# Performance work log

Hardware: AMD Instinct MI355X
Metric: run time of the kernel (lower is better)

The kernel has to match this reference:

```python
import math
import jax, jax.numpy as jnp
from jax import lax

D_MODEL = 1024
BATCH = 32
SEQ = 256
DEPTH = 2
DEC_BATCH = 2
DEC_SEQ = 2048
PAST_LEN = 512

GRID_W = 64
Q_BLOCK = 128
ROPE_THETA = 10000.0
EPS = 1e-6

MLA_HEADS = 8
MLA_NOPE = 64
MLA_ROPE = 32
MLA_V = 64
MLA_Q_LORA = 256
MLA_KV_LORA = 128
MLA_WIDTH = MLA_HEADS * MLA_V
MLA_SCALE = (MLA_NOPE + MLA_ROPE) ** -0.5
DIFF_HEADS = 4
DIFF_HEAD_DIM = 64
DIFF_V = 2 * DIFF_HEAD_DIM
DIFF_WIDTH = DIFF_HEADS * DIFF_V
DIFF_SCALE = DIFF_HEAD_DIM ** -0.5
GQA_HEADS = 8
GQA_KV_HEADS = 2
GQA_HEAD_DIM = 64
GQA_GROUP = GQA_HEADS // GQA_KV_HEADS
GQA_WIDTH = GQA_HEADS * GQA_HEAD_DIM
GQA_SCALE = GQA_HEAD_DIM ** -0.5
SSM_WIDTH = 512
SSM_GROUP = 16
SSM_GROUPS = SSM_WIDTH // SSM_GROUP
SSM_STATE = 64
SSM_DT_MIN = 1e-3
SSM_DT_MAX = 1e-1

N_BRANCH = 4
BRANCH_WIDTH = 512
IN_SPLITS = (MLA_Q_LORA, MLA_KV_LORA, MLA_ROPE,
             DIFF_HEADS * 2 * DIFF_HEAD_DIM, DIFF_HEADS * 2 * DIFF_HEAD_DIM, DIFF_HEADS * DIFF_V,
             GQA_HEADS * GQA_HEAD_DIM, GQA_KV_HEADS * GQA_HEAD_DIM, GQA_KV_HEADS * GQA_HEAD_DIM,
             SSM_WIDTH,
             N_BRANCH * BRANCH_WIDTH,
             N_BRANCH * D_MODEL)
D_IN = sum(IN_SPLITS)


def _rms_norm(x, g):
    xf = x.astype(jnp.float32)
    y = xf * lax.rsqrt(jnp.mean(xf * xf, axis=-1, keepdims=True) + EPS)
    return (y * g.astype(jnp.float32)).astype(x.dtype)


def _modulate(x, g, shift, scale):
    return _rms_norm(x, g) * (1.0 + scale) + shift


def _rope_tables(n_tok, rot_dim):
    rows = n_tok // GRID_W
    row = jnp.repeat(jnp.arange(rows, dtype=jnp.float32), GRID_W)
    col = jnp.tile(jnp.arange(GRID_W, dtype=jnp.float32), rows)
    quarter = rot_dim // 4
    inv = ROPE_THETA ** (-jnp.arange(quarter, dtype=jnp.float32) / quarter)
    ang = jnp.concatenate([row[:, None] * inv, col[:, None] * inv], axis=-1)
    return jnp.cos(ang), jnp.sin(ang)


def _apply_rope(x, cos, sin):
    half = x.shape[-1] // 2
    xf = x.astype(jnp.float32)
    x1, x2 = xf[..., :half], xf[..., half:]
    c, s = cos[:, None, :], sin[:, None, :]
    return jnp.concatenate([x1 * c - x2 * s, x1 * s + x2 * c], axis=-1).astype(x.dtype)


def _sweep_query_blocks(fn, qs):
    b, t = qs[0].shape[0], qs[0].shape[1]
    nb = t // Q_BLOCK
    blocked = tuple(jnp.moveaxis(q.reshape((b, nb, Q_BLOCK) + q.shape[2:]), 1, 0) for q in qs)
    out = lax.map(lambda a: fn(*a), blocked)
    out = jnp.moveaxis(out, 0, 1)
    return out.reshape((b, t) + out.shape[3:])


def _softmax_attn(q, k, v, scale):
    s = jnp.einsum('bqhgd,bshd->bhgqs', q, k).astype(jnp.float32) * scale
    p = jax.nn.softmax(s, axis=-1)
    return jnp.einsum('bhgqs,bshe->bqhge', p.astype(v.dtype), v)


def _lin_combine(left, right):
    a1, b1 = left
    a2, b2 = right
    return a2 * a1, a2 * b1 + b2


def _ssm_direction(u, s0, a_re, a_im, log_dt, b_re, b_im, c_re, c_im):
    f32 = jnp.float32
    lam = lax.complex(a_re.astype(f32), a_im.astype(f32))
    dt = jnp.exp(log_dt.astype(f32))[:, None]
    abar = jnp.exp(lam * dt)
    bbar = ((abar - 1.0) / lam)[..., None] * lax.complex(b_re.astype(f32), b_im.astype(f32))
    cmat = lax.complex(c_re.astype(f32), c_im.astype(f32))
    bu = jnp.einsum('btgn,gpn->btgp', u.astype(jnp.complex64), bbar)
    if s0 is not None:
        bu = bu.at[:, 0].add(abar * s0)
    a = jnp.broadcast_to(abar, bu.shape)
    _, hs = lax.associative_scan(_lin_combine, (a, bu), axis=1)
    y = jnp.real(jnp.einsum('btgp,gnp->btgn', hs, cmat))
    return y, hs[:, -1]


def _mixer(h, p, lam_init, rope, ctx):
    b, t, _ = h.shape
    points, acc = [], 0
    for width in IN_SPLITS[:-1]:
        acc += width
        points.append(acc)
    (q_a, kv_a, k_pe, dq, dk, dv, gq, gk, gv, u, gate_in, merge_in) = jnp.split(h @ p['w_in'], points, axis=-1)
    latent = ctx is not None

    q = (_rms_norm(q_a, p['mla_q_norm']) @ p['w_mla_q_b']).reshape(b, t, MLA_HEADS, MLA_NOPE + MLA_ROPE)
    q_nope, q_pe = q[..., :MLA_NOPE], q[..., MLA_NOPE:]
    c_kv = _rms_norm(kv_a, p['mla_kv_norm'])
    k_pe = k_pe[:, :, None, :]
    if latent:
        q_pe = _apply_rope(q_pe, *rope['mla'])
        ckv_all = jnp.concatenate([ctx['mla_ckv'], c_kv], axis=1)
        kpe_all = jnp.concatenate([ctx['mla_krope'][:, :, None, :], _apply_rope(k_pe, *rope['mla'])], axis=1)
    else:
        ckv_all, kpe_all = c_kv, k_pe
    s_len = ckv_all.shape[1]
    kv = (ckv_all @ p['w_mla_kv_b']).reshape(b, s_len, MLA_HEADS, MLA_NOPE + MLA_V)
    k_a = jnp.concatenate([kv[..., :MLA_NOPE], jnp.broadcast_to(kpe_all, (b, s_len, MLA_HEADS, MLA_ROPE))], axis=-1)
    v_a = kv[..., MLA_NOPE:]
    q_full = jnp.concatenate([q_nope, q_pe], axis=-1)[:, :, :, None, :]
    o_a = _sweep_query_blocks(lambda qb: _softmax_attn(qb, k_a, v_a, MLA_SCALE), (q_full,)).reshape(b, t, MLA_WIDTH)

    dq = dq.reshape(b, t, DIFF_HEADS * 2, DIFF_HEAD_DIM)
    dk = dk.reshape(b, t, DIFF_HEADS * 2, DIFF_HEAD_DIM)
    dv = dv.reshape(b, t, DIFF_HEADS, DIFF_V)
    if latent:
        dq = _apply_rope(dq, *rope['diff'])
        dk_all = jnp.concatenate([ctx['diff_k'], _apply_rope(dk, *rope['diff']).reshape(b, t, DIFF_HEADS, 2, DIFF_HEAD_DIM)], axis=1)
        dv_all = jnp.concatenate([ctx['diff_v'], dv], axis=1)
    else:
        dk_all, dv_all = dk.reshape(b, t, DIFF_HEADS, 2, DIFF_HEAD_DIM), dv
    dq = dq.reshape(b, t, DIFF_HEADS, 2, DIFF_HEAD_DIM)
    f32 = jnp.float32
    lam = (jnp.exp(jnp.sum(p['diff_lq1'].astype(f32) * p['diff_lk1'].astype(f32)))
           - jnp.exp(jnp.sum(p['diff_lq2'].astype(f32) * p['diff_lk2'].astype(f32))) + lam_init)

    def diff_block(qb):
        s = jnp.einsum('bqhmd,bshmd->bhmqs', qb, dk_all).astype(f32) * DIFF_SCALE
        pr = jax.nn.softmax(s, axis=-1)
        w = pr[:, :, 0] - lam * pr[:, :, 1]
        return jnp.einsum('bhqs,bshe->bqhe', w.astype(dv_all.dtype), dv_all)

    o_b = _sweep_query_blocks(diff_block, (dq,))
    o_b = (_rms_norm(o_b, p['diff_subln']) * (1.0 - lam_init)).reshape(b, t, DIFF_WIDTH)

    gq = _rms_norm(gq.reshape(b, t, GQA_HEADS, GQA_HEAD_DIM), p['gqa_q_norm'])
    gk = _rms_norm(gk.reshape(b, t, GQA_KV_HEADS, GQA_HEAD_DIM), p['gqa_k_norm'])
    gv = gv.reshape(b, t, GQA_KV_HEADS, GQA_HEAD_DIM)
    if latent:
        gq = _apply_rope(gq, *rope['gqa'])
        gk_all = jnp.concatenate([ctx['gqa_k'], _apply_rope(gk, *rope['gqa'])], axis=1)
        gv_all = jnp.concatenate([ctx['gqa_v'], gv], axis=1)
    else:
        gk_all, gv_all = gk, gv
    gq5 = gq.reshape(b, t, GQA_KV_HEADS, GQA_GROUP, GQA_HEAD_DIM)
    o_c = _sweep_query_blocks(lambda qb: _softmax_attn(qb, gk_all, gv_all, GQA_SCALE), (gq5,)).reshape(b, t, GQA_WIDTH)

    uf = u.astype(f32)
    ug = uf.reshape(b, t, SSM_GROUPS, SSM_GROUP)
    if latent:
        st = ctx['ssm'].astype(f32)
        s0_f = lax.complex(st[:, 0, ..., 0], st[:, 0, ..., 1])
        s0_b = lax.complex(st[:, 1, ..., 0], st[:, 1, ..., 1])
    else:
        s0_f = s0_b = None
    y_f, hf_last = _ssm_direction(ug, s0_f, p['ssm_a_re'][0], p['ssm_a_im'][0], p['ssm_log_dt'][0],
                                  p['ssm_b_re'][0], p['ssm_b_im'][0], p['ssm_c_re'][0], p['ssm_c_im'][0])
    y_b, hb_last = _ssm_direction(jnp.flip(ug, axis=1), s0_b, p['ssm_a_re'][1], p['ssm_a_im'][1], p['ssm_log_dt'][1],
                                  p['ssm_b_re'][1], p['ssm_b_im'][1], p['ssm_c_re'][1], p['ssm_c_im'][1])
    y = (y_f + jnp.flip(y_b, axis=1)).reshape(b, t, SSM_WIDTH) + p['ssm_d'].astype(f32) * uf
    y = jax.nn.gelu(y).astype(h.dtype)
    o_d = y * jax.nn.sigmoid(y @ p['ssm_glu_w'] + p['ssm_glu_b'])

    br = jnp.stack([o_a, o_b, o_c, o_d], axis=2) * jax.nn.silu(gate_in.reshape(b, t, N_BRANCH, BRANCH_WIDTH))
    br = jnp.einsum('btnw,nwd->btnd', br, p['w_branch_out'])
    merged = jnp.sum(jax.nn.sigmoid(merge_in.reshape(b, t, N_BRANCH, D_MODEL)) * br, axis=2)
    out = merged @ p['w_out']
    if latent:
        return out, None
    ssm_state = jnp.stack([hf_last, hb_last], axis=1)
    side = (c_kv, k_pe[:, :, 0, :], dk_all, dv_all, gk_all, gv_all,
            jnp.stack([jnp.real(ssm_state), jnp.imag(ssm_state)], axis=-1))
    return out, side


def setup_inputs(seed: int = 0) -> dict:
    key = jax.random.key(seed)
    ks = iter(jax.random.split(key, 64))
    f32 = jnp.float32

    def nrm(shape, s=1.0):
        return jax.random.normal(next(ks), shape, f32) * s

    hw = (DEPTH, 2, SSM_GROUPS, SSM_STATE)
    return {
        'x_prompt': nrm((BATCH, SEQ, D_MODEL)),
# ... rest of the reference not shown
```

## Files before the change

### kernel.hip

```cpp
#include <hip/hip_runtime.h>
#include <hip/hip_cooperative_groups.h>
#include <cstdint>
#include <cstdio>
#include <utility>
namespace cg = cooperative_groups;
template <class F, int... I> __device__ __forceinline__ void static_for_(F&& f, std::integer_sequence<int, I...>) { (f(std::integral_constant<int, I>{}), ...); }
template <int N, class F> __device__ __forceinline__ void static_for(F&& f) { static_for_(f, std::make_integer_sequence<int, N>{}); }

#ifndef ONE_LAUNCH
#define ONE_LAUNCH 1
#endif

#define LAS __attribute__((address_space(3)))
typedef _Float16 half_t;
typedef _Float16 half8 __attribute__((ext_vector_type(8)));
typedef _Float16 half4 __attribute__((ext_vector_type(4)));
typedef _Float16 half2v __attribute__((ext_vector_type(2)));
typedef float f32x4 __attribute__((ext_vector_type(4)));
typedef float f32x16 __attribute__((ext_vector_type(16)));
typedef short v4i16_t __attribute__((ext_vector_type(4)));
typedef unsigned u32x2 __attribute__((ext_vector_type(2)));

constexpr int DM = 1024, NPT = 8192, NLT = 4096, NTOK = NPT + NLT, NKEY = 8192 + 2 * 2560;
constexpr int LSEQ = 2048, PSEQ = 256, LKEYS = 2560, PAST = 512;
constexpr int D_IN = 9376, NW1 = 9472;
constexpr int P1COLS = 3328;
constexpr int P1W = 3392;
constexpr int SGW = 2112, HP = 1088, KVP = 1088, YP = 576, MGP = 1088, QAP = 832;
constexpr int WINP = 1088, WOUTP = 1088, WBRP = 576, WGLUP = 576, WQBP = 320, WKVBP = 320;
constexpr float EPS = 1e-6f;
constexpr float LOG2E = 1.4426950408889634f;
constexpr int C_QA = 0, C_KVA = 256, C_KPE = 384, C_DQ = 512, C_DK = 1024, C_DV = 1536, C_GQ = 2048, C_GK = 2560, C_GV = 2688, C_U = 2816;
constexpr size_t O_Y = 0, O_CKV = 12582912, O_KROPE = 14680064, O_DK = 15204352, O_DV = 23592960, O_GK = 31981568, O_GV = 34078720, O_ST = 36175872;

constexpr size_t al256(size_t x) { return (x + 255) & ~(size_t)255; }
constexpr size_t WS_CTRL = 0;
constexpr size_t WS_MOD = 65536;
constexpr size_t WS_LAM = WS_MOD + al256(2 * 3 * 3072 * 4);
constexpr size_t WS_ROPE64 = WS_LAM + 256;
constexpr size_t WS_ROPE32 = WS_ROPE64 + 2048 * 32 * 2 * 4;
constexpr size_t WS_ABAR = WS_ROPE32 + 2048 * 16 * 2 * 4;
constexpr size_t WS_BM = WS_ABAR + 128 * 64 * 2 * 4;
constexpr size_t WS_BSC = WS_BM + 128 * 128 * 16 * 2;
constexpr size_t WS_CM = WS_BSC + 512;
constexpr size_t WS_WIN = WS_CM + 128 * 16 * 128 * 2;
constexpr size_t WS_WQB = WS_WIN + (size_t)2 * NW1 * WINP * 2;
constexpr size_t WS_WKVB = WS_WQB + (size_t)2 * 768 * WQBP * 2;
constexpr size_t WS_WGLU = WS_WKVB + (size_t)2 * 1024 * WKVBP * 2;
constexpr size_t WS_WBR = WS_WGLU + (size_t)2 * 512 * WGLUP * 2;
constexpr size_t WS_WOUT = WS_WBR + (size_t)2 * 4 * 1024 * WBRP * 2;
constexpr size_t WS_H = WS_WOUT + (size_t)2 * 1024 * WOUTP * 2;
constexpr size_t WS_SG = WS_H + (size_t)NTOK * HP * 2;
constexpr size_t WS_P1 = WS_SG + (size_t)NTOK * SGW * 2;
constexpr size_t WS_QA = WS_P1 + (size_t)NKEY * P1W * 2;
constexpr size_t WS_KVA = WS_QA + (size_t)NTOK * QAP * 2;
constexpr size_t WS_Y = WS_KVA + (size_t)NKEY * KVP * 2;
constexpr size_t WS_HEND = WS_Y + (size_t)NTOK * YP * 2;
constexpr size_t WS_A256 = WS_HEND + (size_t)16 * 64 * 64 * 2 * 4;
constexpr size_t WS_END = WS_A256 + (size_t)128 * 64 * 2 * 4;
constexpr int BROP = 4160;
constexpr size_t WS_BRO = WS_P1;
constexpr size_t WS_MG = WS_BRO + (size_t)NTOK * BROP * 2;
static_assert(WS_MG + (size_t)NTOK * MGP * 2 <= WS_Y, "BRO + MG must fit in the dead P1|QA|KVA region");

constexpr int LDS_BYTES = 147456;
constexpr int NTHR = 512;

struct Params {
  const float* in[39];
  float* out;
  char* ws;
};
enum { I_XP = 0, I_XS, I_CCKV, I_CKROPE, I_CDK, I_CDV, I_CGK, I_CGV, I_STATE, I_C, I_CCTX, I_NORMG, I_WMOD, I_BMOD, I_WIN, I_QNORM, I_WQB, I_KVNORM, I_WKVB,
       I_LQ1, I_LK1, I_LQ2, I_LK2, I_SUBLN, I_GQN, I_GKN, I_ARE, I_AIM, I_LOGDT, I_BRE, I_BIM, I_CRE, I_CIM, I_SSMD, I_GLUW, I_GLUB, I_WBR, I_WOUT, I_FNORM };

__device__ __forceinline__ float wave_sum(float v) {
#pragma unroll
  for (int o = 1; o < 64; o <<= 1) v += __shfl_xor(v, o);
  return v;
}
__device__ __forceinline__ float sigmoidf_(float x) { return __builtin_amdgcn_rcpf(1.0f + __builtin_amdgcn_exp2f(-1.4426950408889634f * x)); }
__device__ __forceinline__ float siluf_(float x) { return x * __builtin_amdgcn_rcpf(1.0f + __builtin_amdgcn_exp2f(-1.4426950408889634f * x)); }
__device__ __forceinline__ float gelu_tanh(float x) {
  const float z = 0.7978845608028654f * (x + 0.044715f * x * x * x);
  const float e = __expf(2.0f * z);
  const float th = 1.0f - 2.0f / (e + 1.0f);
  return 0.5f * x * (1.0f + th);
}
__device__ __forceinline__ half4 to_half4(f32x4 v) { half4 h; h[0] = (half_t)v[0]; h[1] = (half_t)v[1]; h[2] = (half_t)v[2]; h[3] = (half_t)v[3]; return h; }
__device__ __forceinline__ f32x4 to_f32x4(half4 h) { f32x4 v; v[0] = (float)h[0]; v[1] = (float)h[1]; v[2] = (float)h[2]; v[3] = (float)h[3]; return v; }
__device__ __forceinline__ int tile_keyrow(int rt) {
  if (rt < 32) return rt * 256;
  const int j = rt - 32; return 8192 + (j >> 3) * LKEYS + PAST + (j & 7) * 256;
}
__device__ __forceinline__ int tok_keyrow(int t) {
  if (t < NPT) return t;
  const int j = t - NPT; return 8192 + (j >> 11) * LKEYS + PAST + (j & 2047);
}
__device__ __forceinline__ int tok_modrow(int t) { return t < NPT ? 0 : 1 + ((t - NPT) >> 11); }
__device__ __forceinline__ float swap_add(float v) {
  auto rr = __builtin_amdgcn_permlane32_swap(__float_as_uint(v), __float_as_uint(v), false, false);
  return __uint_as_float(rr[0]) + __uint_as_float(rr[1]);
}
__device__ __forceinline__ float swap_max(float v) {
  auto rr = __builtin_amdgcn_permlane32_swap(__float_as_uint(v), __float_as_uint(v), false, false);
  return fmaxf(__uint_as_float(rr[0]), __uint_as_float(rr[1]));
}

__device__ __forceinline__ int lds_byte(int r, int c) { const int st = (r >> 4) * 2 + (c >> 5), rr = r & 15, cc = c & 31, ob = rr * 64 + cc * 2; return st * 1024 + (ob ^ (((ob >> 9) & 1) << 5)); }
__device__ __forceinline__ void stage_rc(int b, int& R, int& C) { const int st = b / 1024, sb = b % 1024, swz = sb ^ (((sb >> 9) & 1) << 5); R = (st >> 1) * 16 + swz / 64; C = (st & 1) * 32 + (swz % 64) / 2; }
constexpr int HTB = 16384, GSTAGE = 3 * HTB;
#define WAIT_V(n) asm volatile("s_waitcnt vmcnt(" #n ")" ::: "memory")
#define WAIT_L0() asm volatile("s_waitcnt lgkmcnt(0)" ::: "memory")
#define BAR() __builtin_amdgcn_s_barrier()

__device__ __forceinline__ void glds16(const half_t* src, LAS char* dst) {
  __builtin_amdgcn_global_load_lds((const unsigned*)src, (LAS unsigned*)dst, 16, 0, 0);
}

__device__ __forceinline__ int ltid() { int t = threadIdx.x; asm volatile("" : "+v"(t)); return t; }
__device__ __forceinline__ void gemm_kloop(f32x4 (&acc)[4][4], const half_t* __restrict__ A, int lda, const half_t* __restrict__ Bt, int ldb, int K, LAS char* lds) {
  const int tid = ltid(), lane = tid & 63, wid = tid >> 6, wr = wid >> 1, wc = wid & 1, fr = lane & 15, fq = lane >> 4;
  int R0, C0, R1, C1;
  stage_rc(tid * 16, R0, C0); stage_rc(tid * 16 + 8192, R1, C1);
  const unsigned oa0 = (unsigned)(R0 * lda + C0) * 2u, oa1 = (unsigned)(R1 * lda + C1) * 2u;
  const unsigned ob0 = (unsigned)(R0 * ldb + C0) * 2u, ob1 = (unsigned)(R1 * ldb + C1) * 2u;
  const char* Ab = (const char*)A; const char* Ab1 = Ab + (size_t)128 * lda * 2; const char* Bb = (const char*)Bt;
  LAS char* d0 = lds + tid * 16;
  const int nt = K >> 6;
  const int aoff0 = (wr >> 1) * HTB + lds_byte((wr & 1) * 64 + fr, fq * 8), boff0 = 2 * HTB + lds_byte(wc * 64 + fr, fq * 8);
#define GSTG(kt, buf) do { LAS char* d_ = d0 + (buf) * GSTAGE; const size_t ko_ = (size_t)(kt) * 128; \
    glds16((const half_t*)(Ab + ko_ + oa0), d_); glds16((const half_t*)(Ab + ko_ + oa1), d_ + 8192); \
    glds16((const half_t*)(Ab1 + ko_ + oa0), d_ + HTB); glds16((const half_t*)(Ab1 + ko_ + oa1), d_ + HTB + 8192); \
    glds16((const half_t*)(Bb + ko_ + ob0), d_ + 2 * HTB); glds16((const half_t*)(Bb + ko_ + ob1), d_ + 2 * HTB + 8192); } while (0)
  GSTG(0, 0);
  for (int t = 0; t < nt; ++t) {
    if (t + 1 < nt) { GSTG(t + 1, (t + 1) & 1); WAIT_V(6); } else { WAIT_V(0); }
    BAR();
    LAS char* base = lds + (t & 1) * GSTAGE;
#pragma unroll
    for (int kk = 0; kk < 2; ++kk) {
      half8 a[4], b[4];
#pragma unroll
      for (int m = 0; m < 4; ++m) { a[m] = *(LAS half8*)(base + aoff0 + m * 2048 + kk * 1024); b[m] = *(LAS half8*)(base + boff0 + m * 2048 + kk * 1024); }
#pragma unroll
      for (int m = 0; m < 4; ++m)
#pragma unroll
        for (int n = 0; n < 4; ++n) acc[m][n] = __builtin_amdgcn_mfma_f32_16x16x32_f16(b[n], a[m], acc[m][n], 0, 0, 0);
    }
    WAIT_L0(); BAR();
  }
#undef GSTG
}
__device__ __forceinline__ void zero_acc(f32x4 (&acc)[4][4]) {
#pragma unroll
  for (int m = 0; m < 4; ++m)
#pragma unroll
    for (int n = 0; n < 4; ++n) acc[m][n] = (f32x4){0.f, 0.f, 0.f, 0.f};
}
#define EPI_COORDS const int tid = ltid(), lane = tid & 63, wid = tid >> 6, wr = wid >> 1, wc = wid & 1, fr = lane & 15, fq = lane >> 4; (void)wr; (void)wc; (void)fr; (void)fq;


constexpr int STG_ROWB = 272;
__device__ __forceinline__ void stage_tile(const f32x4 (&v)[4][4], LAS char* lds) {
  EPI_COORDS
#pragma unroll
  for (int m = 0; m < 4; ++m)
#pragma unroll
    for (int n = 0; n < 4; ++n) *(LAS half4*)(lds + (wr * 64 + m * 16 + fr) * STG_ROWB + (wc * 64 + n * 16 + fq * 4) * 2) = to_half4(v[m][n]);
}
template <class F> __device__ __forceinline__ void drain_tile(LAS char* lds, F f) {
  const int tid = ltid();
  __syncthreads();
#pragma unroll
  for (int i = 0; i < 8; ++i) {
    const int idx = i * 512 + tid, row = idx >> 4, ch = idx & 15;
    const half8 v = *(LAS half8*)(lds + row * STG_ROWB + ch * 16);
    f(row, ch * 8, v);
  }
  __syncthreads();
}


__device__ __forceinline__ int fl_byte(int r, int c) { return (r >> 3) * 1024 + (r & 7) * 128 + ((((c >> 3) ^ (r & 7)) & 7) << 4) + (c & 7) * 2; }
__device__ __forceinline__ void fl_stage_rc(int b, int& R, int& C) { const int st = b >> 10, row = (b >> 7) & 7, ch = (b >> 4) & 7; R = st * 8 + row; C = ((ch ^ row) & 7) * 8; }
__device__ __forceinline__ void gemm256_kloop(f32x4 (&acc)[2][2][4][2], const half_t* __restrict__ A, int lda, const half_t* __restrict__ Bt, int ldb, int K, LAS char* lds,
                                              int bgap = 0, int bhalf = 128, int abl = 0) {
  const int tid = ltid(), lane = tid & 63, wid = tid >> 6, wr = wid >> 2, wc = wid & 3, fr = lane & 15, fq = lane >> 4;
  int R0, C0, R1, C1;
  fl_stage_rc(tid * 16, R0, C0); fl_stage_rc(tid * 16 + 8192, R1, C1);
  const unsigned oa0 = (unsigned)(R0 * lda + C0) * 2u, oa1 = (unsigned)(R1 * lda + C1) * 2u;
  const unsigned ob0 = (unsigned)((R0 + (R0 >> 6) * bgap) * ldb + C0) * 2u, ob1 = (unsigned)((R1 + (R1 >> 6) * bgap) * ldb + C1) * 2u;
  const char* Ab0 = (const char*)A; const char* Ab1 = Ab0 + (size_t)128 * lda * 2;
  const char* Bb0 = (const char*)Bt; const char* Bb1 = Bb0 + (size_t)bhalf * ldb * 2;
  LAS char* d0 = lds + tid * 16;
  const int nt = K >> 6;
  const int aoff = fl_byte(wr * 64 + fr, fq * 8), boff = fl_byte(wc * 32 + fr, fq * 8);
#define G_SA(b, h) (((b) * 2 + (h)) * HTB)
#define G_SB(b, h) ((4 + (b) * 2 + (h)) * HTB)
#define G_STAGE_A(b, h, kt) do { if (abl & 4) break; const char* s_ = ((h) ? Ab1 : Ab0) + (size_t)(kt) * 128; LAS char* d_ = d0 + G_SA(b, h); glds16((const half_t*)(s_ + oa0), d_); glds16((const half_t*)(s_ + oa1), d_ + 8192); } while (0)
#define G_STAGE_B(b, h, kt) do { if (abl & 4) break; const char* s_ = ((h) ? Bb1 : Bb0) + (size_t)(kt) * 128; LAS char* d_ = d0 + G_SB(b, h); glds16((const half_t*)(s_ + ob0), d_); glds16((const half_t*)(s_ + ob1), d_ + 8192); } while (0)
#define G_LDA(dst, b, h) do { if (abl & 2) break; _Pragma("unroll") for (int m = 0; m < 4; ++m) _Pragma("unroll") for (int k = 0; k < 2; ++k) dst[m][k] = *(LAS half8*)(lds + G_SA(b, h) + ((aoff + m * 2048) ^ (k * 64))); } while (0)
#define G_LDB(dst, b, h) do { if (abl & 2) break; _Pragma("unroll") for (int n = 0; n < 2; ++n) _Pragma("unroll") for (int k = 0; k < 2; ++k) dst[n][k] = *(LAS half8*)(lds + G_SB(b, h) + ((boff + n * 2048) ^ (k * 64))); } while (0)
#define G_MMA(ai, bj, At_, Bt_) do { if (abl & 1) break; __builtin_amdgcn_s_setprio(1); _Pragma("unroll") for (int m = 0; m < 4; ++m) _Pragma("unroll") for (int n = 0; n < 2; ++n) _Pragma("unroll") for (int k = 0; k < 2; ++k) \
    acc[ai][bj][m][n] = __builtin_amdgcn_mfma_f32_16x16x32_f16(Bt_[n][k], At_[m][k], acc[ai][bj][m][n], 0, 0, 0); __builtin_amdgcn_s_setprio(0); } while (0)
#define G_WAIT_L(n) asm volatile("s_waitcnt lgkmcnt(" #n ")" ::: "memory")
#define G_SCHED __builtin_amdgcn_sched_barrier(0)
  half8 At[4][2], B0[2][2], B1[2][2];
  G_STAGE_B(0, 0, 0); G_STAGE_B(0, 1, 0); G_STAGE_A(0, 0, 0); G_STAGE_A(0, 1, 0);
  if (wr == 1) BAR();
  WAIT_V(2); BAR();
  G_STAGE_B(1, 0, 1); G_STAGE_A(1, 0, 1); G_STAGE_B(1, 1, 1);
  WAIT_V(6); BAR();
  for (int t = 0; t < nt; t += 2) {
    const bool last = (t == nt - 2);
    const int t2 = last ? 0 : t + 2, t3 = t2 + 1;
    G_LDB(B0, 0, 0); G_LDB(B1, 0, 1); G_SCHED; G_LDA(At, 0, 0); G_STAGE_A(1, 1, t + 1);
    WAIT_V(8); G_WAIT_L(0); BAR(); G_MMA(0, 0, At, B0); G_MMA(0, 1, At, B1); BAR(); G_SCHED;
    G_LDA(At, 0, 1); G_STAGE_B(0, 0, t2); G_STAGE_B(0, 1, t2); G_STAGE_A(0, 0, t2);
    WAIT_V(8); G_WAIT_L(0); BAR(); G_MMA(1, 0, At, B0); G_MMA(1, 1, At, B1); BAR(); G_SCHED;
    G_LDB(B0, 1, 0); G_LDB(B1, 1, 1); G_SCHED; G_LDA(At, 1, 0); G_STAGE_A(0, 1, t2);
    WAIT_V(8); G_WAIT_L(0); BAR(); G_MMA(0, 0, At, B0); G_MMA(0, 1, At, B1); BAR(); G_SCHED;
    G_LDA(At, 1, 1); G_STAGE_B(1, 0, t3); G_STAGE_B(1, 1, t3); G_STAGE_A(1, 0, t3);
    WAIT_V(8); G_WAIT_L(0); BAR(); G_MMA(1, 0, At, B0); G_MMA(1, 1, At, B1); BAR(); G_SCHED;
  }
  WAIT_V(0);
  if (wr == 0) BAR();
  BAR();
#undef G_SA
#undef G_SB
#undef G_STAGE_A
#undef G_STAGE_B
#undef G_LDA
#undef G_LDB
#undef G_MMA
#undef G_WAIT_L
#undef G_SCHED
}
__device__ __forceinline__ void zero_acc256(f32x4 (&acc)[2][2][4][2]) {
#pragma unroll
  for (int a = 0; a < 2; ++a)
#pragma unroll
    for (int b = 0; b < 2; ++b)
#pragma unroll
      for (int m = 0; m < 4; ++m)
#pragma unroll
        for (int n = 0; n < 2; ++n) acc[a][b][m][n] = (f32x4){0.f, 0.f, 0.f, 0.f};
}
constexpr int TSTR = 528;
__device__ __forceinline__ void stage_full256(const f32x4 (&acc)[2][2][4][2], LAS char* lds) {
  const int tid = ltid(), lane = tid & 63, wid = tid >> 6, wr = wid >> 2, wc = wid & 3, fr = lane & 15, fq = lane >> 4;
#pragma unroll
  for (int ai = 0; ai < 2; ++ai)
#pragma unroll
    for (int bj = 0; bj < 2; ++bj)
#pragma unroll
      for (int m = 0; m < 4; ++m)
#pragma unroll
        for (int n = 0; n < 2; ++n)
          *(LAS half4*)(lds + (ai * 128 + wr * 64 + m * 16 + fr) * TSTR + (bj * 128 + wc * 32 + n * 16 + fq * 4) * 2) = to_half4(acc[ai][bj][m][n]);
}
template <class F> __device__ __forceinline__ void drain_full256(LAS char* lds, F f) {
  const int tid = ltid();
  __syncthreads();
#pragma unroll
  for (int i = 0; i < 16; ++i) {
    const int idx = i * 512 + tid, row = idx >> 5, ch = idx & 31;
    const half8 v = *(LAS half8*)(lds + row * TSTR + ch * 16);
    f(row, ch * 8, v);
  }
  __syncthreads();
}
__device__ __forceinline__ void stage_half256(const f32x4 (&acc)[2][2][4][2], int bj, LAS char* lds) {
  const int tid = ltid(), lane = tid & 63, wid = tid >> 6, wr = wid >> 2, wc = wid & 3, fr = lane & 15, fq = lane >> 4;
#pragma unroll
  for (int ai = 0; ai < 2; ++ai)
#pragma unroll
    for (int m = 0; m < 4; ++m)
#pragma unroll
      for (int n = 0; n < 2; ++n)
        *(LAS half4*)(lds + (ai * 128 + wr * 64 + m * 16 + fr) * STG_ROWB + (wc * 32 + n * 16 + fq * 4) * 2) = to_half4(bj ? acc[ai][1][m][n] : acc[ai][0][m][n]);
}

__device__ void transpose_tile(const float* __restrict__ src, int lds_src, int Ksrc, half_t* __restrict__ dst, int dpitch, int n0, int k0, int colshift_mode, LAS char* lds) {
  LAS float* tile = (LAS float*)lds;
  const int tid = ltid();
  const int c4 = (tid & 15) * 4;
#pragma unroll
  for (int i = 0; i < 2; ++i) {
    const int kk = (tid >> 4) + i * 32;
    const int n = n0 + c4;
    int col = n; bool valid = (k0 + kk) < Ksrc;
    if (colshift_mode == 1) { if (n >= 416 && n < 512) valid = false; else if (n >= 512) col = n - 96; }
    f32x4 v = (f32x4){0.f, 0.f, 0.f, 0.f};
    if (valid) v = *(const f32x4*)(src + (size_t)(k0 + kk) * lds_src + col);
    tile[kk * 65 + c4 + 0] = v[0]; tile[kk * 65 + c4 + 1] = v[1]; tile[kk * 65 + c4 + 2] = v[2]; tile[kk * 65 + c4 + 3] = v[3];
  }
  __syncthreads();
  {
    const int n = tid >> 3, kc = (tid & 7) * 8;
    half8 h;
#pragma unroll
    for (int j = 0; j < 8; ++j) h[j] = (half_t)tile[(kc + j) * 65 + n];
    *(half8*)(dst + (size_t)(n0 + n) * dpitch + k0 + kc) = h;
  }
  __syncthreads();
}

__device__ void phase_prologue(const Params& P, LAS char* lds) {
  const int tid = ltid();
  char* ws = P.ws;
  constexpr int T_WIN = (NW1 / 64) * 16, T_WQB = 12 * 4, T_WKVB = 16 * 4, T_WGLU = 8 * 8, T_WBR = 4 * 16 * 8, T_WOUT = 16 * 16;
  constexpr int T_LAYER = T_WIN + T_WQB + T_WKVB + T_WGLU + T_WBR + T_WOUT;
  constexpr int U_TR = 2 * T_LAYER, U_MOD = 192, U_SSM = 16, U_ROPE = 192;
  constexpr int U_ALL = U_TR + U_MOD + U_SSM + U_ROPE;
  for (int u = blockIdx.x; u < U_ALL; u += gridDim.x) {
    if (u < U_TR) {
      const int l = u / T_LAYER; int r = u % T_LAYER;
      if (r < T_WIN) { transpose_tile(P.in[I_WIN] + (size_t)l * 1024 * D_IN, D_IN, 1024, (half_t*)(ws + WS_WIN) + (size_t)l * NW1 * WINP, WINP, (r >> 4) * 64, (r & 15) * 64, 1, lds); continue; }
      r -= T_WIN;
      if (r < T_WQB) { transpose_tile(P.in[I_WQB] + (size_t)l * 256 * 768, 768, 256, (half_t*)(ws + WS_WQB) + (size_t)l * 768 * WQBP, WQBP, (r >> 2) * 64, (r & 3) * 64, 0, lds); continue; }
      r -= T_WQB;
      if (r < T_WKVB) { transpose_tile(P.in[I_WKVB] + (size_t)l * 128 * 1024, 1024, 128, (half_t*)(ws + WS_WKVB) + (size_t)l * 1024 * WKVBP, WKVBP, (r >> 2) * 64, (r & 3) * 64, 0, lds); continue; }
      r -= T_WKVB;
      if (r < T_WGLU) { transpose_tile(P.in[I_GLUW] + (size_t)l * 512 * 512, 512, 512, (half_t*)(ws + WS_WGLU) + (size_t)l * 512 * WGLUP, WGLUP, (r >> 3) * 64, (r & 7) * 64, 0, lds); continue; }
      r -= T_WGLU;
      if (r < T_WBR) { const int n = r / 128, rr = r % 128;
        transpose_tile(P.in[I_WBR] + ((size_t)l * 4 + n) * 512 * 1024, 1024, 512, (half_t*)(ws + WS_WBR) + ((size_t)l * 4 + n) * 1024 * WBRP, WBRP, (rr >> 3) * 64, (rr & 7) * 64, 0, lds); continue; }
      r -= T_WBR;
      transpose_tile(P.in[I_WOUT] + (size_t)l * 1024 * 1024, 1024, 1024, (half_t*)(ws + WS_WOUT) + (size_t)l * 1024 * WOUTP, WOUTP, (r >> 4) * 64, (r & 15) * 64, 0, lds);
      continue;
    }
    int v = u - U_TR;
    if (v < U_MOD) {
      const int l = v / 96, n0 = (v % 96) * 32;
      const int nn = tid & 31, ks = tid >> 5;
      const float* w = P.in[I_WMOD] + (size_t)l * 1024 * 3072 + n0 + nn;
      float s0 = 0.f, s1 = 0.f, s2 = 0.f;
      for (int k = ks * 64; k < ks * 64 + 64; ++k) {
        const float wv = w[(size_t)k * 3072];
        s0 += siluf_(P.in[I_CCTX][k]) * wv; s1 += siluf_(P.in[I_C][k]) * wv; s2 += siluf_(P.in[I_C][1024 + k]) * wv;
      }
      LAS float* red = (LAS float*)lds;
      red[(0 * 16 + ks) * 32 + nn] = s0; red[(1 * 16 + ks) * 32 + nn] = s1; red[(2 * 16 + ks) * 32 + nn] = s2;
      __syncthreads();
      if (tid < 96) {
        const int r = tid >> 5, n = tid & 31; float s = 0.f;
        for (int k = 0; k < 16; ++k) s += red[(r * 16 + k) * 32 + n];
        ((float*)(ws + WS_MOD))[((size_t)l * 3 + r) * 3072 + n0 + n] = s + P.in[I_BMOD][(size_t)l * 3072 + n0 + n];
      }
      __syncthreads();
      continue;
    }
    v -= U_MOD;
    if (v < U_SSM) {
      const int e = v * 512 + tid;
      const int p = e & 63, idx = e >> 6;
      const double are = P.in[I_ARE][e], aim = P.in[I_AIM][e];
      const double dt = exp((double)P.in[I_LOGDT][idx]);
      const double mag = exp(are * dt), ang = aim * dt;
      const double abr = mag * cos(ang), abi = mag * sin(ang);
      const double nr = abr - 1.0, ni = abi, den = are * are + aim * aim;
      const double cr = (nr * are + ni * aim) / den, ci = (ni * are - nr * aim) / den;
      float* ab = (float*)(ws + WS_ABAR); ab[e * 2] = (float)abr; ab[e * 2 + 1] = (float)abi;
      { const double m256 = exp(256.0 * are * dt), a256 = 256.0 * ang; float* a2 = (float*)(ws + WS_A256); a2[e * 2] = (float)(m256 * cos(a256)); a2[e * 2 + 1] = (float)(m256 * sin(a256)); }
      const float sc = exp2f(ceilf(-log2f((float)dt)));
      if (p == 0) ((float*)(ws + WS_BSC))[idx] = 1.0f / sc;
      half_t* bm = (half_t*)(ws + WS_BM) + (size_t)idx * 2048;
      half_t* cm = (half_t*)(ws + WS_CM) + (size_t)idx * 2048;
      for (int n = 0; n < 16; ++n) {
        const double br = P.in[I_BRE][(size_t)e * 16 + n], bi = P.in[I_BIM][(size_t)e * 16 + n];
        bm[(2 * p) * 16 + n] = (half_t)(float)((cr * br - ci * bi) * sc);
        bm[(2 * p + 1) * 16 + n] = (half_t)(float)((cr * bi + ci * br) * sc);
        cm[n * 128 + 2 * p] = (half_t)P.in[I_CRE][((size_t)idx * 16 + n) * 64 + p];
        cm[n * 128 + 2 * p + 1] = (half_t)(-P.in[I_CIM][((size_t)idx * 16 + n) * 64 + p]);
      }
      if (v == 0 && tid < 2) {
        const int l = tid; float a = 0.f, b = 0.f;
        for (int i = 0; i < 64; ++i) { a += P.in[I_LQ1][l * 64 + i] * P.in[I_LK1][l * 64 + i]; b += P.in[I_LQ2][l * 64 + i] * P.in[I_LK2][l * 64 + i]; }
        const float lam_init = 0.8f - 0.6f * expf(-0.3f * (float)l);
        ((float*)(ws + WS_LAM))[l] = expf(a) - expf(b) + lam_init;
      }
      continue;
    }
    v -= U_SSM;
    {
      const int e = v * 512 + tid;
      const int s = e / 48, j = e % 48;
      const float row = (float)(s >> 6), col = (float)(s & 63);
      if (j < 32) {
        const int q = j & 15; const float inv = powf(10000.0f, -(float)q / 16.0f);
        const float ang = (j < 16 ? row : col) * inv; float sn, cs; sincosf(ang, &sn, &cs);
        float* t = (float*)(ws + WS_ROPE64) + ((size_t)s * 32 + j) * 2; t[0] = cs; t[1] = sn;
      } else {
        const int jj = j - 32, q = jj & 7; const float inv = powf(10000.0f, -(float)q / 8.0f);
        const float ang = (jj < 8 ? row : col) * inv; float sn, cs; sincosf(ang, &sn, &cs);
        float* t = (float*)(ws + WS_ROPE32) + ((size_t)s * 16 + jj) * 2; t[0] = cs; t[1] = sn;
      }
    }
  }
}

__device__ __forceinline__ const float* xin_row(const Params& P, int l, int row) {
  if (l == 0) return row < NPT ? P.in[I_XP] + (size_t)row * DM : P.in[I_XS] + (size_t)(row - NPT) * DM;
  return P.out + (size_t)row * DM;
}
__device__ void phase_norm(const Params& P, int l) {
  const int tid_ = ltid(), lane = tid_ & 63, wid = tid_ >> 6;
  const float* g = P.in[I_NORMG] + l * DM;
  for (int row = blockIdx.x * 8 + wid; row < NTOK; row += gridDim.x * 8) {
    const float* x = xin_row(P, l, row);
    const float* mod = (const float*)(P.ws + WS_MOD) + ((size_t)l * 3 + tok_modrow(row)) * 3072;
    f32x4 v[4]; float ss = 0.f;
#pragma unroll
    for (int i = 0; i < 4; ++i) { v[i] = *(const f32x4*)(x + i * 256 + lane * 4); ss += v[i][0] * v[i][0] + v[i][1] * v[i][1] + v[i][2] * v[i][2] + v[i][3] * v[i][3]; }
    ss = wave_sum(ss);
    const float rstd = rsqrtf(ss * (1.0f / DM) + EPS);
    half_t* h = (half_t*)(P.ws + WS_H) + (size_t)row * HP;
#pragma unroll
    for (int i = 0; i < 4; ++i) {
      const int c = i * 256 + lane * 4;
      const f32x4 gg = *(const f32x4*)(g + c), sh = *(const f32x4*)(mod + c), sc = *(const f32x4*)(mod + 1024 + c);
      f32x4 o;
#pragma unroll
      for (int j = 0; j < 4; ++j) o[j] = v[i][j] * rstd * gg[j] * (1.0f + sc[j]) + sh[j];
      *(half4*)(h + c) = to_half4(o);
    }
  }
}
__device__ void phase_final(const Params& P) {
  const int tid_ = ltid(), lane = tid_ & 63, wid = tid_ >> 6;
  const float* g = P.in[I_FNORM];
  for (int row = blockIdx.x * 8 + wid; row < NTOK; row += gridDim.x * 8) {
    float* x = P.out + (size_t)row * DM;
    f32x4 v[4]; float ss = 0.f;
#pragma unroll
    for (int i = 0; i < 4; ++i) { v[i] = *(const f32x4*)(x + i * 256 + lane * 4); ss += v[i][0] * v[i][0] + v[i][1] * v[i][1] + v[i][2] * v[i][2] + v[i][3] * v[i][3]; }
    ss = wave_sum(ss);
    const float rstd = rsqrtf(ss * (1.0f / DM) + EPS);
#pragma unroll
    for (int i = 0; i < 4; ++i) {
      const int c = i * 256 + lane * 4;
      const f32x4 gg = *(const f32x4*)(g + c);
      f32x4 o;
#pragma unroll
      for (int j = 0; j < 4; ++j) o[j] = v[i][j] * rstd * gg[j];
      *(f32x4*)(x + c) = o;
    }
  }
}

__device__ __forceinline__ float red16(float v) { v += __shfl_xor(v, 1); v += __shfl_xor(v, 2); v += __shfl_xor(v, 4); v += __shfl_xor(v, 8); return v; }
__device__ void post_tile(const Params& P, int l, int rt, int ct, LAS char* lds) {
  const int tid_ = ltid(), lane = tid_ & 63, wid = tid_ >> 6;
  const bool latent = rt >= 32;
  half_t* P1 = (half_t*)(P.ws + WS_P1) + (size_t)tile_keyrow(rt) * P1W + ct * 256 + lane * 4;
  float* out = P.out;
  const float qs = 0.125f * LOG2E;
  f32x4 gvec = (f32x4){1.f, 1.f, 1.f, 1.f};
  if (ct == 0) gvec = *(const f32x4*)(P.in[I_QNORM] + l * 256 + lane * 4);
  else if (ct == 1) { if (lane < 32) gvec = *(const f32x4*)(P.in[I_KVNORM] + l * 128 + lane * 4); }
  else if (ct == 8 || ct == 9) gvec = *(const f32x4*)(P.in[I_GQN] + l * 64 + (lane & 15) * 4);
  else if (ct == 10) { if (lane < 32) gvec = *(const f32x4*)(P.in[I_GKN] + l * 64 + (lane & 15) * 4); }
  const bool rope64 = latent && ((ct >= 2 && ct <= 5) || ct == 8 || ct == 9 || (ct == 10 && lane < 32));
  const bool rope32 = latent && ct == 1 && lane >= 32 && lane < 40;
  const bool second = (ct == 1) ? (lane >= 36) : ((lane & 8) != 0);
  const int ridx = (ct == 1) ? ((lane & 3) * 4) : ((lane & 7) * 4);
  constexpr int RG = 8;
  const bool anyrope = latent && (ct <= 5 || ct >= 8) && ct <= 10 && ct != 0;
  const float* tbase = rope32 ? (const float*)(P.ws + WS_ROPE32) + ridx * 2 : (const float*)(P.ws + WS_ROPE64) + ridx * 2;
  const int tstride = rope32 ? 32 : 64;
  const int pos0 = latent ? ((rt - 32) & 7) * 256 + wid * 32 : 0;
  f32x4 csA[RG], csB[RG];
  if (anyrope && (rope64 || rope32)) {
#pragma unroll
    for (int q = 0; q < RG; ++q) { const float* tb = tbase + (size_t)(pos0 + q) * tstride; csA[q] = *(const f32x4*)tb; csB[q] = *(const f32x4*)(tb + 4); }
  }
  for (int r0 = 0; r0 < 32; r0 += RG) {
    f32x4 v[RG], cA[RG], cB[RG];
#pragma unroll
    for (int q = 0; q < RG; ++q) { v[q] = to_f32x4(*(LAS half4*)(lds + (wid * 32 + r0 + q) * TSTR + lane * 8)); cA[q] = csA[q]; cB[q] = csB[q]; }
    if (anyrope && (rope64 || rope32) && r0 + RG < 32) {
#pragma unroll
      for (int q = 0; q < RG; ++q) { const float* tb = tbase + (size_t)(pos0 + r0 + RG + q) * tstride; csA[q] = *(const f32x4*)tb; csB[q] = *(const f32x4*)(tb + 4); }
    }
    if (ct == 0 || ct == 1 || ct == 8 || ct == 9 || ct == 10) {
      float ss[RG];
#pragma unroll
      for (int q = 0; q < RG; ++q) { ss[q] = v[q][0] * v[q][0] + v[q][1] * v[q][1] + v[q][2] * v[q][2] + v[q][3] * v[q][3]; if (ct == 1 && lane >= 32) ss[q] = 0.f; }
      if (ct <= 1) {
#pragma unroll
        for (int o = 1; o < 64; o <<= 1)
#pragma unroll
          for (int q = 0; q < RG; ++q) ss[q] += __shfl_xor(ss[q], o);
      } else {
#pragma unroll
        for (int o = 1; o < 16; o <<= 1)
#pragma unroll
          for (int q = 0; q < RG; ++q) ss[q] += __shfl_xor(ss[q], o);
      }
      const float inv_n = (ct == 0) ? (1.0f / 256.0f) : (ct == 1) ? (1.0f / 128.0f) : (1.0f / 64.0f);
      const bool doit = (ct == 0) || (ct == 1 && lane < 32) || ct == 8 || ct == 9 || (ct == 10 && lane < 32);
      if (doit) {
#pragma unroll
        for (int q = 0; q < RG; ++q) { const float rs = rsqrtf(ss[q] * inv_n + EPS); v[q] = v[q] * rs * gvec; }
      }
    }
    if (anyrope) {
      f32x4 pv[RG];
#pragma unroll
      for (int q = 0; q < RG; ++q)
#pragma unroll
        for (int j = 0; j < 4; ++j) pv[q][j] = __shfl_xor(v[q][j], (ct == 1) ? 4 : 8);
      if (rope64 || rope32) {
#pragma unroll
        for (int q = 0; q < RG; ++q) {
          const float c[4] = {cA[q][0], cA[q][2], cB[q][0], cB[q][2]}, sn[4] = {cA[q][1], cA[q][3], cB[q][1], cB[q][3]};
#pragma unroll
          for (int j = 0; j < 4; ++j) v[q][j] = second ? (pv[q][j] * sn[j] + v[q][j] * c[j]) : (v[q][j] * c[j] - pv[q][j] * sn[j]);
        }
      }
    }
    if (ct == 2 || ct == 3 || ct == 8 || ct == 9) {
#pragma unroll
      for (int q = 0; q < RG; ++q) v[q] = v[q] * qs;
    }
#pragma unroll
    for (int q = 0; q < RG; ++q) {
      const int r = wid * 32 + r0 + q;
      *(half4*)(P1 + (size_t)r * P1W) = to_half4(v[q]);
      if (!latent) {
        const size_t sidx = ((size_t)rt * 2 + l) * 256 + r;
        if (ct == 1) { if (lane < 32) *(f32x4*)(out + O_CKV + sidx * 128 + lane * 4) = v[q]; else if (lane < 40) *(f32x4*)(out + O_KROPE + sidx * 32 + (lane - 32) * 4) = v[q]; }
        else if (ct == 4 || ct == 5) *(f32x4*)(out + O_DK + sidx * 512 + (ct - 4) * 256 + lane * 4) = v[q];
        else if (ct == 6 || ct == 7) *(f32x4*)(out + O_DV + sidx * 512 + (ct - 6) * 256 + lane * 4) = v[q];
        else if (ct == 10) { if (lane < 32) *(f32x4*)(out + O_GK + sidx * 128 + lane * 4) = v[q]; else *(f32x4*)(out + O_GV + sidx * 128 + (lane - 32) * 4) = v[q]; }
      }
    }
  }
}

__device__ void phase_gemm1(const Params& P, int l, LAS char* lds) {
  const half_t* H = (const half_t*)(P.ws + WS_H);
  const half_t* W = (const half_t*)(P.ws + WS_WIN) + (size_t)l * NW1 * WINP;
  half_t* SG = (half_t*)(P.ws + WS_SG);
  constexpr int NCT = 21, NU = 48 * NCT, NCACHE = 2 * PAST / 8;
  for (int uu = blockIdx.x; uu < NU + NCACHE; uu += gridDim.x) {
    if (uu >= NU) {
      const int tid_ = ltid(), lane = tid_ & 63, wid = tid_ >> 6;
      const int j = (uu - NU) * 8 + wid, b = j >> 9, s = j & 511;
      half_t* row = (half_t*)(P.ws + WS_P1) + (size_t)(8192 + b * LKEYS + s) * P1W;
      const size_t cb = ((size_t)b * 2 + l) * PAST + s;
      const float* ckv = P.in[I_CCKV] + cb * 128; const float* kro = P.in[I_CKROPE] + cb * 32;
      const float* dk = P.in[I_CDK] + cb * 512;   const float* dv = P.in[I_CDV] + cb * 512;
      const float* gk = P.in[I_CGK] + cb * 128;   const float* gv = P.in[I_CGV] + cb * 128;
      if (lane < 32) {
        *(half4*)(row + C_KVA + lane * 4) = to_half4(*(const f32x4*)(ckv + lane * 4));
        *(half4*)(row + C_GK + lane * 4) = to_half4(*(const f32x4*)(gk + lane * 4));
        *(half4*)(row + C_GV + lane * 4) = to_half4(*(const f32x4*)(gv + lane * 4));
        *(half4*)(row + C_KPE + lane * 4) = to_half4(lane < 8 ? *(const f32x4*)(kro + lane * 4) : (f32x4){0.f, 0.f, 0.f, 0.f});
      }
#pragma unroll
      for (int i = 0; i < 2; ++i) {
        *(half4*)(row + C_DK + (i * 64 + lane) * 4) = to_half4(*(const f32x4*)(dk + (i * 64 + lane) * 4));
        *(half4*)(row + C_DV + (i * 64 + lane) * 4) = to_half4(*(const f32x4*)(dv + (i * 64 + lane) * 4));
      }
      continue;
    }
    const int u = uu;
    const int ci = u / 48, rt = u % 48;
    const int ct = (ci < 16) ? ((ci & 1) ? 13 + (ci >> 1) : (ci >> 1)) : ci - 8;
    f32x4 acc[2][2][4][2]; zero_acc256(acc);
    gemm256_kloop(acc, H + (size_t)rt * 256 * HP, HP, W + (size_t)ct * 256 * WINP, WINP, 1024, lds);
    if (ct < 13) {
      stage_full256(acc, lds);
      __syncthreads();
      post_tile(P, l, rt, ct, lds);
      __syncthreads();
      continue;
    }
#pragma unroll
    for (int a = 0; a < 2; ++a)
#pragma unroll
      for (int b2 = 0; b2 < 2; ++b2)
#pragma unroll
        for (int m = 0; m < 4; ++m)
#pragma unroll
          for (int n = 0; n < 2; ++n)
#pragma unroll
            for (int j = 0; j < 4; ++j) acc[a][b2][m][n][j] = siluf_(acc[a][b2][m][n][j]);
    half_t* dst = SG + (size_t)rt * 256 * SGW + (ct - 13) * 256;
    stage_full256(acc, lds);
    drain_full256(lds, [&](int row, int c8, half8 v) { *(half8*)(dst + (size_t)row * SGW + c8) = v; });
  }
}

template <bool STATE_ONLY> __device__ void ssm_tile(const Params& P, int l, int rt, int oct, LAS char* lds);
__device__ void phase_gemm2(const Params& P, int l, LAS char* lds) {
  const half_t* P1 = (const half_t*)(P.ws + WS_P1);
  const half_t* WQ = (const half_t*)(P.ws + WS_WQB) + (size_t)l * 768 * WQBP;
  const half_t* WK = (const half_t*)(P.ws + WS_WKVB) + (size_t)l * 1024 * WKVBP;
  half_t* QA = (half_t*)(P.ws + WS_QA); half_t* KVA = (half_t*)(P.ws + WS_KVA);
  constexpr int NUS = 64, NUQ = 48 * 6, NUK = 52 * 8;
  const float qscale = 0.10206207261596575f * LOG2E;
  for (int uu = blockIdx.x; uu < NUS + NUQ + NUK; uu += gridDim.x) {
    if (uu < NUS) { ssm_tile<true>(P, l, 32 + (uu >> 2), uu & 3, lds); __syncthreads(); continue; }
    const int u = uu - NUS;
    f32x4 acc[4][4]; zero_acc(acc);
    if (u < NUQ) {
      const int ct = u / 48, rt = u % 48;
      gemm_kloop(acc, P1 + (size_t)tile_keyrow(rt) * P1W + C_QA, P1W, WQ + (size_t)ct * 128 * WQBP, WQBP, 256, lds);
      {
        EPI_COORDS
        const bool latent = rt >= 32;
#pragma unroll
        for (int m = 0; m < 4; ++m) {
          const int r = rt * 256 + wr * 64 + m * 16 + fr;
          const float* r32 = (const float*)(P.ws + WS_ROPE32) + (size_t)(latent ? ((r - NPT) & 2047) : 0) * 32;
#pragma unroll
          for (int np = 0; np < 2; ++np) {
            const int cb = ct * 128 + wc * 64 + np * 32;
            f32x4 v0 = acc[m][np * 2], v1 = acc[m][np * 2 + 1];
            if (latent && (cb % 96) == 64) {
#pragma unroll
              for (int j = 0; j < 4; ++j) { const int a = fq * 4 + j; const float c = r32[a * 2], s = r32[a * 2 + 1];
                const float x1 = v0[j], x2 = v1[j]; v0[j] = x1 * c - x2 * s; v1[j] = x1 * s + x2 * c; }
            }
            acc[m][np * 2] = v0 * qscale; acc[m][np * 2 + 1] = v1 * qscale;
          }
        }
      }
      stage_tile(acc, lds);
      half_t* dst = QA + (size_t)rt * 256 * QAP + ct * 128;
      drain_tile(lds, [&](int row, int c8, half8 v) { *(half8*)(dst + (size_t)row * QAP + c8) = v; });
    } else {
      const int v = u - NUQ, ct = v / 52, rt = v % 52;
      gemm_kloop(acc, P1 + (size_t)rt * 256 * P1W + C_KVA, P1W, WK + (size_t)ct * 128 * WKVBP, WKVBP, 128, lds);
      stage_tile(acc, lds);
      half_t* dst = KVA + (size_t)rt * 256 * KVP + ct * 128;
      drain_tile(lds, [&](int row, int c8, half8 vv) { *(half8*)(dst + (size_t)row * KVP + c8) = vv; });
    }
  }
}

__device__ __forceinline__ int crow(int r, int hi) { return (r & 3) + 8 * (r >> 2) + 4 * hi; }
constexpr int KSTR = 64 * 16 + 16;
constexpr int ATT_NST = 3;
template <int NCH1, int NCH2, int DV>
__device__ __forceinline__ void attn_pass(const half_t* __restrict__ Q, int ldq, const half_t* __restrict__ K1, int ldk1, const half_t* __restrict__ K2, int ldk2,
                                          const half_t* __restrict__ V, int ldv, int nkeys, LAS char* lds, f32x16 (&o)[DV / 32], float& linv, int pf = 0) {
  constexpr int NCH = NCH1 + NCH2, ND0 = NCH / 2, NDB = DV / 32;
  constexpr int KSL = ((NCH * KSTR + 255) / 256) * 256, VSL = NDB * 4096, VOFF0 = ATT_NST * KSL;
  constexpr int PKW = (NCH + 7) / 8, PVW = (NDB * 4) / 8;
  const int tid = ltid(), lane = tid & 63, wid = __builtin_amdgcn_readfirstlane(tid >> 6), r32 = lane & 31, hi = lane >> 5;
  half8 qf[ND0];
  {
    const half_t* qp = Q + (size_t)(wid * 32 + r32) * ldq + hi * 8;
#pragma unroll
    for (int d0 = 0; d0 < ND0; ++d0) qf[d0] = *(const half8*)(qp + d0 * 16);
  }
  const half_t* kbase[PKW]; int kld[PKW], kdst[PKW];
  const half_t* vbase[PVW]; int vdst[PVW], vlo[PVW];
#pragma unroll
  for (int i = 0; i < PKW; ++i) {
    int c = wid + 8 * i; if (c >= NCH) c = wid;
    kdst[i] = c * KSTR;
    if (c < NCH1) { kbase[i] = K1 + c * 8; kld[i] = ldk1; } else { kbase[i] = K2 + (c - NCH1) * 8; kld[i] = ldk2; }
  }
#pragma unroll
  for (int i = 0; i < PVW; ++i) {
    const int q = wid + 8 * i, dblk = q >> 2, rg = q & 3;
    vdst[i] = VOFF0 + dblk * 4096 + rg * 1024;
    vbase[i] = V + (size_t)(rg * 16) * ldv + dblk * 32;
    vlo[i] = (lane >> 2) * ldv + (lane & 3) * 8;
  }
  const int nt = nkeys >> 6;
  LAS char* ldl = lds + lane * 16;
#define AT_KDMA(t, sl) do { _Pragma("unroll") for (int i = 0; i < PKW; ++i) glds16(kbase[i] + (size_t)(((t) * 64 + lane) * kld[i]), ldl + (sl) * KSL + kdst[i]); } while (0)
#define AT_VDMA(t, sl) do { _Pragma("unroll") for (int i = 0; i < PVW; ++i) glds16(vbase[i] + (size_t)(t) * 64 * ldv + vlo[i], ldl + (sl) * VSL + vdst[i]); } while (0)
#define AT_VMWAIT(full) do { if (full) { if (PKW + PVW == 2) WAIT_V(2); else if (PKW + PVW == 3) WAIT_V(3); else WAIT_V(4); } else WAIT_V(0); } while (0)
#define AT_NEXT(x) (((x) == ATT_NST - 1) ? 0 : (x) + 1)
  const int la = wid >> 2;
  AT_KDMA(0, 0); AT_KDMA(1, 1); AT_VDMA(0, 0);
  if (la) { AT_KDMA(2, 2); AT_VDMA(1, 1); }
  WAIT_V(0);
  __syncthreads();
  float mrun = 0.f;
  f32x16 negm;
  float lrun = 0.f;
#pragma unroll
  for (int r = 0; r < 16; ++r) negm[r] = 0.f;
  half8 ones;
#pragma unroll
  for (int j = 0; j < 8; ++j) ones[j] = (half_t)1.0f;
#pragma unroll
  for (int d = 0; d < NDB; ++d)
#pragma unroll
    for (int r = 0; r < 16; ++r) o[d][r] = 0.f;
  const int koff = hi * KSTR + r32 * 16;
  const int voff = VOFF0 + (4 * hi + ((lane & 15) >> 2)) * 64 + ((lane >> 4) & 1) * 32 + (lane & 3) * 8;
  half8 pb[4];
// ... 684 lines not shown
```

Measured before the change: 1.417 ms.

## Transpose weight tiles per wavefront and split prologue work across block groups

The weight transpose in the prologue is restructured so that each 64-lane wavefront handles a whole 64x64 tile in its own LDS slice, with 16 loads in flight per lane, and synchronises with wave barriers instead of block-wide __syncthreads. The prologue schedule is also rearranged: the first 16 blocks do the SSM init plus part of the modulation/rope work, and the remaining blocks do the rest of mod/rope and then all transpose tiles spread across their 8 waves. The aim is to cut block-level barrier stalls and raise memory-level parallelism in the one-time weight conversion. The cost is higher register pressure (16 f32x4 per lane) and a larger LDS footprint (8 waves × 64×65 floats), and the blockIdx-based index remapping is fragile.

```diff
diff --git a/kernel.hip b/kernel.hip
--- a/kernel.hip
+++ b/kernel.hip
@@ -282,29 +282,36 @@
         *(LAS half4*)(lds + (ai * 128 + wr * 64 + m * 16 + fr) * STG_ROWB + (wc * 32 + n * 16 + fq * 4) * 2) = to_half4(bj ? acc[ai][1][m][n] : acc[ai][0][m][n]);
 }
 
-__device__ void transpose_tile(const float* __restrict__ src, int lds_src, int Ksrc, half_t* __restrict__ dst, int dpitch, int n0, int k0, int colshift_mode, LAS char* lds) {
-  LAS float* tile = (LAS float*)lds;
-  const int tid = ltid();
-  const int c4 = (tid & 15) * 4;
-#pragma unroll
-  for (int i = 0; i < 2; ++i) {
-    const int kk = (tid >> 4) + i * 32;
-    const int n = n0 + c4;
-    int col = n; bool valid = (k0 + kk) < Ksrc;
-    if (colshift_mode == 1) { if (n >= 416 && n < 512) valid = false; else if (n >= 512) col = n - 96; }
-    f32x4 v = (f32x4){0.f, 0.f, 0.f, 0.f};
-    if (valid) v = *(const f32x4*)(src + (size_t)(k0 + kk) * lds_src + col);
-    tile[kk * 65 + c4 + 0] = v[0]; tile[kk * 65 + c4 + 1] = v[1]; tile[kk * 65 + c4 + 2] = v[2]; tile[kk * 65 + c4 + 3] = v[3];
-  }
-  __syncthreads();
-  {
-    const int n = tid >> 3, kc = (tid & 7) * 8;
+__device__ __forceinline__ void transpose_tile(const float* __restrict__ src, int lds_src, int Ksrc, half_t* __restrict__ dst, int dpitch, int n0, int k0, int colshift_mode, LAS char* wlds) {
+  LAS float* tile = (LAS float*)wlds;
+  const int lane = ltid() & 63;
+  const int c4 = (lane & 15) * 4, kr = lane >> 4;
+  const int n = n0 + c4;
+  int col = n; bool cvalid = true;
+  if (colshift_mode == 1) { if (n >= 416 && n < 512) cvalid = false; else if (n >= 512) col = n - 96; }
+  f32x4 v[16];
+#pragma unroll
+  for (int i = 0; i < 16; ++i) {
+    const int kk = kr + i * 4;
+    v[i] = (f32x4){0.f, 0.f, 0.f, 0.f};
+    if (cvalid && (k0 + kk) < Ksrc) v[i] = *(const f32x4*)(src + (size_t)(k0 + kk) * lds_src + col);
+  }
+#pragma unroll
+  for (int i = 0; i < 16; ++i) {
+    const int kk = kr + i * 4;
+    tile[kk * 65 + c4 + 0] = v[i][0]; tile[kk * 65 + c4 + 1] = v[i][1]; tile[kk * 65 + c4 + 2] = v[i][2]; tile[kk * 65 + c4 + 3] = v[i][3];
+  }
+  __builtin_amdgcn_fence(__ATOMIC_RELEASE, "wavefront"); __builtin_amdgcn_wave_barrier(); __builtin_amdgcn_fence(__ATOMIC_ACQUIRE, "wavefront");
+  const int kc = (lane & 7) * 8;
+#pragma unroll
+  for (int i = 0; i < 8; ++i) {
+    const int nn = (lane >> 3) + i * 8;
     half8 h;
 #pragma unroll
-    for (int j = 0; j < 8; ++j) h[j] = (half_t)tile[(kc + j) * 65 + n];
-    *(half8*)(dst + (size_t)(n0 + n) * dpitch + k0 + kc) = h;
-  }
-  __syncthreads();
+    for (int j = 0; j < 8; ++j) h[j] = (half_t)tile[(kc + j) * 65 + nn];
+    *(half8*)(dst + (size_t)(n0 + nn) * dpitch + k0 + kc) = h;
+  }
+  __builtin_amdgcn_fence(__ATOMIC_RELEASE, "wavefront"); __builtin_amdgcn_wave_barrier(); __builtin_amdgcn_fence(__ATOMIC_ACQUIRE, "wavefront");
 }
 
 __device__ void phase_prologue(const Params& P, LAS char* lds) {
@@ -314,24 +321,11 @@
   constexpr int T_LAYER = T_WIN + T_WQB + T_WKVB + T_WGLU + T_WBR + T_WOUT;
   constexpr int U_TR = 2 * T_LAYER, U_MOD = 192, U_SSM = 16, U_ROPE = 192;
   constexpr int U_ALL = U_TR + U_MOD + U_SSM + U_ROPE;
-  for (int u = blockIdx.x; u < U_ALL; u += gridDim.x) {
-    if (u < U_TR) {
-      const int l = u / T_LAYER; int r = u % T_LAYER;
-      if (r < T_WIN) { transpose_tile(P.in[I_WIN] + (size_t)l * 1024 * D_IN, D_IN, 1024, (half_t*)(ws + WS_WIN) + (size_t)l * NW1 * WINP, WINP, (r >> 4) * 64, (r & 15) * 64, 1, lds); continue; }
-      r -= T_WIN;
-      if (r < T_WQB) { transpose_tile(P.in[I_WQB] + (size_t)l * 256 * 768, 768, 256, (half_t*)(ws + WS_WQB) + (size_t)l * 768 * WQBP, WQBP, (r >> 2) * 64, (r & 3) * 64, 0, lds); continue; }
-      r -= T_WQB;
-      if (r < T_WKVB) { transpose_tile(P.in[I_WKVB] + (size_t)l * 128 * 1024, 1024, 128, (half_t*)(ws + WS_WKVB) + (size_t)l * 1024 * WKVBP, WKVBP, (r >> 2) * 64, (r & 3) * 64, 0, lds); continue; }
-      r -= T_WKVB;
-      if (r < T_WGLU) { transpose_tile(P.in[I_GLUW] + (size_t)l * 512 * 512, 512, 512, (half_t*)(ws + WS_WGLU) + (size_t)l * 512 * WGLUP, WGLUP, (r >> 3) * 64, (r & 7) * 64, 0, lds); continue; }
-      r -= T_WGLU;
-      if (r < T_WBR) { const int n = r / 128, rr = r % 128;
-        transpose_tile(P.in[I_WBR] + ((size_t)l * 4 + n) * 512 * 1024, 1024, 512, (half_t*)(ws + WS_WBR) + ((size_t)l * 4 + n) * 1024 * WBRP, WBRP, (rr >> 3) * 64, (rr & 7) * 64, 0, lds); continue; }
-      r -= T_WBR;
-      transpose_tile(P.in[I_WOUT] + (size_t)l * 1024 * 1024, 1024, 1024, (half_t*)(ws + WS_WOUT) + (size_t)l * 1024 * WOUTP, WOUTP, (r >> 4) * 64, (r & 15) * 64, 0, lds);
-      continue;
-    }
-    int v = u - U_TR;
+  const int nbw = (int)gridDim.x - 16;
+  for (int u = (blockIdx.x < 16) ? (U_MOD + (int)blockIdx.x) : ((int)blockIdx.x - 16); u < U_MOD + U_SSM + U_ROPE; u += nbw) {
+    int v = u;
+    if (blockIdx.x >= 16 && v >= U_MOD) v += U_SSM;
+    if (v >= U_MOD + U_SSM + U_ROPE) break;
     if (v < U_MOD) {
       const int l = v / 96, n0 = (v % 96) * 32;
       const int nn = tid & 31, ks = tid >> 5;
@@ -397,6 +391,25 @@
         const float ang = (jj < 8 ? row : col) * inv; float sn, cs; sincosf(ang, &sn, &cs);
         float* t = (float*)(ws + WS_ROPE32) + ((size_t)s * 16 + jj) * 2; t[0] = cs; t[1] = sn;
       }
+    }
+  }
+  __syncthreads();
+  if (blockIdx.x >= 16) {
+    LAS char* wl = lds + (tid >> 6) * (64 * 65 * 4);
+    for (int u = (tid >> 6) * nbw + ((int)blockIdx.x - 16); u < U_TR; u += 8 * nbw) {
+      const int l = u / T_LAYER; int r = u % T_LAYER;
+      if (r < T_WIN) { transpose_tile(P.in[I_WIN] + (size_t)l * 1024 * D_IN, D_IN, 1024, (half_t*)(ws + WS_WIN) + (size_t)l * NW1 * WINP, WINP, (r >> 4) * 64, (r & 15) * 64, 1, wl); continue; }
+      r -= T_WIN;
+      if (r < T_WQB) { transpose_tile(P.in[I_WQB] + (size_t)l * 256 * 768, 768, 256, (half_t*)(ws + WS_WQB) + (size_t)l * 768 * WQBP, WQBP, (r >> 2) * 64, (r & 3) * 64, 0, wl); continue; }
+      r -= T_WQB;
+      if (r < T_WKVB) { transpose_tile(P.in[I_WKVB] + (size_t)l * 128 * 1024, 1024, 128, (half_t*)(ws + WS_WKVB) + (size_t)l * 1024 * WKVBP, WKVBP, (r >> 2) * 64, (r & 3) * 64, 0, wl); continue; }
+      r -= T_WKVB;
+      if (r < T_WGLU) { transpose_tile(P.in[I_GLUW] + (size_t)l * 512 * 512, 512, 512, (half_t*)(ws + WS_WGLU) + (size_t)l * 512 * WGLUP, WGLUP, (r >> 3) * 64, (r & 7) * 64, 0, wl); continue; }
+      r -= T_WGLU;
+      if (r < T_WBR) { const int n = r / 128, rr = r % 128;
+        transpose_tile(P.in[I_WBR] + ((size_t)l * 4 + n) * 512 * 1024, 1024, 512, (half_t*)(ws + WS_WBR) + ((size_t)l * 4 + n) * 1024 * WBRP, WBRP, (rr >> 3) * 64, (rr & 7) * 64, 0, wl); continue; }
+      r -= T_WBR;
+      transpose_tile(P.in[I_WOUT] + (size_t)l * 1024 * 1024, 1024, 1024, (half_t*)(ws + WS_WOUT) + (size_t)l * 1024 * WOUTP, WOUTP, (r >> 4) * 64, (r & 15) * 64, 0, wl);
     }
   }
 }
```

Result: no change. 1.398 ms (-1.3%).
